# Kernel tuning notes

Hardware: AMD Instinct MI355X
Metric: run time of the kernel (lower is better)

The kernel has to match this reference:

```python
import math
import jax, jax.numpy as jnp
from jax import lax
import numpy as np


D_MODEL = 2048
BATCH = 4
SEQ = 4096
DEPTH = 4
DEC_BATCH = 8
DEC_SEQ = 4096

HYENA_WIDTH = 1024
HYENA_ORDER = 2
FILTER_HIDDEN = 64
N_BANDS = 16
FILTER_FEAT = 1 + 2 * N_BANDS
FAST_DECAY_PCT = 0.3
SLOW_DECAY_PCT = 1.5
DECAY_TARGET = 1e-2
ATTN_GROUPS = ((128, 1), (512, 4), (2048, 16))
N_GROUPS = len(ATTN_GROUPS)
HEADS_PER_GROUP = 8
HEAD_DIM = 64
N_ATTN_HEADS = N_GROUPS * HEADS_PER_GROUP
ATTN_WIDTH = N_ATTN_HEADS * HEAD_DIM
ATTN_OUT = HEADS_PER_GROUP * HEAD_DIM
REL_BUCKETS = 32
REL_MAX_DIST = 1024
D_FF = 5632
NORM_EPS = 1e-6
N_MOD = 6
IN_COLS = 3 * HYENA_WIDTH + 3 * ATTN_WIDTH + 2 * D_MODEL
NEG_INF = -1e30


def rms_norm(x, g):
    xf = x.astype(jnp.float32)
    y = xf * lax.rsqrt(jnp.mean(xf * xf, axis=-1, keepdims=True) + NORM_EPS)
    return (y * g.astype(jnp.float32)).astype(x.dtype)


def dwconv3(x, w, b):
    xp = jnp.pad(x, ((0, 0), (1, 1), (0, 0)))
    return xp[:, :-2] * w[0] + xp[:, 1:-1] * w[1] + xp[:, 2:] * w[2] + b


def hyena_filters(L, w1, b1, fr1, w2, b2, fr2, w3):
    f32 = jnp.float32
    t = jnp.linspace(0.0, 1.0, L, dtype=f32)[:, None]
    pos = jnp.arange(L, dtype=f32)[:, None]
    bands = jnp.linspace(1e-4, N_BANDS - 1, N_BANDS, dtype=f32)[None, :]
    ang = (2.0 * math.pi / L) * pos * bands
    feat = jnp.concatenate([t, jnp.cos(ang), -jnp.sin(ang)], axis=-1)
    h = jnp.sin(fr1.astype(f32) * (feat @ w1.astype(f32) + b1.astype(f32)))
    h = jnp.sin(fr2.astype(f32) * (h @ w2.astype(f32) + b2.astype(f32)))
    h = (h @ w3.astype(f32)).reshape(L, 2, HYENA_ORDER, HYENA_WIDTH)
    max_decay = math.log(DECAY_TARGET) / FAST_DECAY_PCT
    min_decay = math.log(DECAY_TARGET) / SLOW_DECAY_PCT
    deltas = jnp.abs(jnp.linspace(min_decay, max_decay, HYENA_WIDTH, dtype=f32))
    h = h * jnp.exp(-t * deltas)[:, None, None, :]
    k2 = jnp.concatenate([h[:, 0], jnp.zeros((1, HYENA_ORDER, HYENA_WIDTH), f32), h[:0:-1, 1]], axis=0)
    k2 = k2 / jnp.sum(jnp.abs(k2), axis=0, keepdims=True)
    return jnp.fft.rfft(k2, axis=0)


def hyena_mix(u, conv_w, conv_b, K, hy_bias):
    L = u.shape[1]
    f32 = jnp.float32
    uc = dwconv3(u, conv_w, conv_b).astype(f32)
    v, x1, x2 = jnp.split(uc, 3, axis=-1)
    bias = hy_bias.astype(f32)
    z = v
    for o, xg in enumerate((x1, x2)):
        y = jnp.fft.irfft(jnp.fft.rfft(z, n=2 * L, axis=1) * K[None, :, o, :], n=2 * L, axis=1)[:, :L]
        z = xg * (y + bias[o] * z)
    return z.astype(u.dtype)


def t5_bucket(rel):
    nb = REL_BUCKETS // 2
    ret = (rel > 0).astype(np.int32) * nb
    n = np.abs(rel)
    max_exact = nb // 2
    large = max_exact + (np.log(np.maximum(n, 1) / max_exact) / np.log(REL_MAX_DIST / max_exact)
                         * (nb - max_exact)).astype(np.int32)
    large = np.minimum(large, nb - 1)
    return ret + np.where(n < max_exact, n, large)


def dilated_group_attn(q, k, v, rel_bias_g, dil, n_side):
    B, L, H, E = q.shape
    blk = n_side
    chunk = dil * blk
    Lp = -(-L // chunk) * chunk
    M = Lp // dil
    nb = M // blk

    def to_classes(a):
        a = jnp.pad(a, ((0, 0), (0, Lp - L), (0, 0), (0, 0)))
        return a.reshape(B, M, dil, H, E).transpose(0, 2, 3, 1, 4)

    def windows(a):
        a = jnp.pad(a, ((0, 0), (0, 0), (0, 0), (blk, blk), (0, 0))).reshape(B, dil, H, nb + 2, blk, E)
        return jnp.concatenate([a[:, :, :, :-2], a[:, :, :, 1:-1], a[:, :, :, 2:]], axis=4)

    qb = to_classes(q).reshape(B, dil, H, nb, blk, E)
    kw = windows(to_classes(k))
    vw = windows(to_classes(v)).astype(jnp.float32)

    qq = np.arange(blk)[:, None]
    kk = np.arange(3 * blk)[None, :]
    j = kk - blk - qq
    band = np.abs(j) <= n_side
    pos = np.arange(Lp).reshape(M, dil).T
    valid = np.pad(pos < L, ((0, 0), (blk, blk))).reshape(dil, nb + 2, blk)
    kvalid = np.concatenate([valid[:, :-2], valid[:, 1:-1], valid[:, 2:]], axis=2)
    mask = band[None, None] & kvalid[:, :, None, :]
    bias = jnp.transpose(rel_bias_g[t5_bucket(j * dil)], (2, 0, 1)).astype(jnp.float32)

    s = jnp.einsum('bdhnqe,bdhnke->bdhnqk', qb, kw, preferred_element_type=jnp.float32) / math.sqrt(E)
    s = jnp.where(mask[None, :, None], s + bias[None, None, :, None], NEG_INF)
    m = jnp.max(s, axis=-1, keepdims=True)
    p = jnp.exp(s - m)
    den = jnp.sum(p, axis=-1, keepdims=True)
    o = jnp.einsum('bdhnqk,bdhnke->bdhnqe', p, vw) / den
    lse = (m + jnp.log(den))[..., 0]
    o = o.reshape(B, dil, H, M, E).transpose(0, 3, 1, 2, 4).reshape(B, Lp, H, E)[:, :L]
    lse = lse.reshape(B, dil, H, M).transpose(0, 3, 1, 2).reshape(B, Lp, H)[:, :L]
    return o, lse


def dilated_attention(qkv, rel_bias):
    B, L, _ = qkv.shape
    q, k, v = [a.reshape(B, L, N_GROUPS, HEADS_PER_GROUP, HEAD_DIM) for a in jnp.split(qkv, 3, axis=-1)]
    outs, lses = [], []
    for g, (window, dil) in enumerate(ATTN_GROUPS):
        n_side = (window // 2) // dil
        o, lse = dilated_group_attn(q[:, :, g], k[:, :, g], v[:, :, g],
                                    rel_bias[:, g * HEADS_PER_GROUP:(g + 1) * HEADS_PER_GROUP], dil, n_side)
        outs.append(o)
        lses.append(lse)
    wts = jax.nn.softmax(jnp.stack(lses, axis=2), axis=2)
    o = jnp.sum(wts[..., None] * jnp.stack(outs, axis=2), axis=2)
    return o.reshape(B, L, ATTN_OUT).astype(qkv.dtype)


def encoder_trunk(x, c, p):
    L = x.shape[1]
    cs = jax.nn.silu(c)
    for l in range(DEPTH):
        mod = cs @ p['ada_w'][l] + p['ada_b'][l]
        sh1, sc1, g1, sh2, sc2, g2 = jnp.split(mod[:, None, :], N_MOD, axis=-1)
        h = rms_norm(x, p['norm1_g'][l]) * (1 + sc1) + sh1
        u = h @ p['w_in'][l]
        u_hy, u_at, u_gate = jnp.split(u, [3 * HYENA_WIDTH, 3 * HYENA_WIDTH + 3 * ATTN_WIDTH], axis=-1)
        K = hyena_filters(L, p['filt_w1'][l], p['filt_b1'][l], p['filt_freq1'][l],
                          p['filt_w2'][l], p['filt_b2'][l], p['filt_freq2'][l], p['filt_w3'][l])
        y_hy = hyena_mix(u_hy, p['hy_conv_w'][l], p['hy_conv_b'][l], K, p['hy_bias'][l])
        y_at = dilated_attention(u_at, p['rel_bias'])
        g_hy, g_at = jnp.split(jax.nn.sigmoid(u_gate + p['b_gate'][l]), 2, axis=-1)
        merged = g_hy * (y_hy @ p['w_br_hy'][l]) + g_at * (y_at @ p['w_br_attn'][l])
        x = x + g1 * (merged @ p['w_out'][l])
        h = rms_norm(x, p['norm2_g'][l]) * (1 + sc2) + sh2
        a, gt = jnp.split(h @ p['ffn_up'][l], 2, axis=-1)
        gt = dwconv3(gt, p['ffn_conv_w'][l], p['ffn_conv_b'][l])
        x = x + g2 * ((jax.nn.silu(gt) * a) @ p['ffn_down'][l])
    return rms_norm(x, p['final_g'])


def setup_inputs(seed: int = 0) -> dict:
    key = jax.random.key(seed)
    ks = jax.random.split(key, 32)
    f32 = jnp.float32

    def nrm(k, shape, scale):
        return scale * jax.random.normal(k, shape, f32)

    D, HW = D_MODEL, HYENA_WIDTH
    return {
        'x_prompt': nrm(ks[0], (BATCH, SEQ, D), 1.0),
        'x_sample': nrm(ks[1], (DEC_BATCH, DEC_SEQ, D), 1.0),
        'c_prompt': nrm(ks[2], (BATCH, D), 1.0),
        'c_sample': nrm(ks[3], (DEC_BATCH, D), 1.0),
        'ada_w': nrm(ks[4], (DEPTH, D, N_MOD * D), 0.5 * D ** -0.5),
        'ada_b': nrm(ks[5], (DEPTH, N_MOD * D), 0.02),
        'norm1_g': 1.0 + nrm(ks[6], (DEPTH, D), 0.01),
        'w_in': nrm(ks[7], (DEPTH, D, IN_COLS), D ** -0.5),
        'b_gate': nrm(ks[8], (DEPTH, 2 * D), 0.01),
        'hy_conv_w': nrm(ks[9], (DEPTH, 3, 3 * HW), 3 ** -0.5),
        'hy_conv_b': nrm(ks[10], (DEPTH, 3 * HW), 0.01),
        'filt_w1': nrm(ks[11], (DEPTH, FILTER_FEAT, FILTER_HIDDEN), FILTER_FEAT ** -0.5),
        'filt_b1': nrm(ks[12], (DEPTH, FILTER_HIDDEN), 0.01),
        'filt_freq1': 1.0 + nrm(ks[13], (DEPTH, FILTER_HIDDEN), 0.01),
        'filt_w2': nrm(ks[14], (DEPTH, FILTER_HIDDEN, FILTER_HIDDEN), FILTER_HIDDEN ** -0.5),
        'filt_b2': nrm(ks[15], (DEPTH, FILTER_HIDDEN), 0.01),
        'filt_freq2': 1.0 + nrm(ks[16], (DEPTH, FILTER_HIDDEN), 0.01),
        'filt_w3': nrm(ks[17], (DEPTH, FILTER_HIDDEN, 2 * HYENA_ORDER * HW), FILTER_HIDDEN ** -0.5),
        'hy_bias': nrm(ks[18], (DEPTH, HYENA_ORDER, HW), 0.5),
        'rel_bias': nrm(ks[19], (REL_BUCKETS, N_ATTN_HEADS), 0.5),
        'w_br_hy': nrm(ks[20], (DEPTH, HW, D), HW ** -0.5),
        'w_br_attn': nrm(ks[21], (DEPTH, ATTN_OUT, D), ATTN_OUT ** -0.5),
        'w_out': nrm(ks[22], (DEPTH, D, D), D ** -0.5),
        'norm2_g': 1.0 + nrm(ks[23], (DEPTH, D), 0.01),
        'ffn_up': nrm(ks[24], (DEPTH, D, 2 * D_FF), D ** -0.5),
        'ffn_conv_w': nrm(ks[25], (DEPTH, 3, D_FF), 3 ** -0.5),
        'ffn_conv_b': nrm(ks[26], (DEPTH, D_FF), 0.01),
        'ffn_down': nrm(ks[27], (DEPTH, D_FF, D), D_FF ** -0.5),
        'final_g': 1.0 + nrm(ks[28], (D,), 0.01),
    }


def reference(x_prompt, x_sample, c_prompt, c_sample, ada_w, ada_b, norm1_g, w_in, b_gate,
              hy_conv_w, hy_conv_b, filt_w1, filt_b1, filt_freq1, filt_w2, filt_b2, filt_freq2,
              filt_w3, hy_bias, rel_bias, w_br_hy, w_br_attn, w_out, norm2_g, ffn_up,
              ffn_conv_w, ffn_conv_b, ffn_down, final_g):
    params = {
        'ada_w': ada_w, 'ada_b': ada_b, 'norm1_g': norm1_g, 'w_in': w_in, 'b_gate': b_gate,
        'hy_conv_w': hy_conv_w, 'hy_conv_b': hy_conv_b, 'filt_w1': filt_w1, 'filt_b1': filt_b1,
        'filt_freq1': filt_freq1, 'filt_w2': filt_w2, 'filt_b2': filt_b2, 'filt_freq2': filt_freq2,
        'filt_w3': filt_w3, 'hy_bias': hy_bias, 'rel_bias': rel_bias, 'w_br_hy': w_br_hy,
        'w_br_attn': w_br_attn, 'w_out': w_out, 'norm2_g': norm2_g, 'ffn_up': ffn_up,
        'ffn_conv_w': ffn_conv_w, 'ffn_conv_b': ffn_conv_b, 'ffn_down': ffn_down, 'final_g': final_g,
    }
    y_prompt = encoder_trunk(x_prompt, c_prompt, params)
    y_sample = encoder_trunk(x_sample, c_sample, params)
    return (y_prompt, y_sample)
```

## Files before the change

kernel.hip:

```cpp
#include <hip/hip_runtime.h>
#include <cstdio>
#include <cstdint>
#define DEV __device__ __forceinline__
#define DEVCONST __device__
#define LAS __attribute__((address_space(3)))
#define SYNC() __syncthreads()
#define F2U(x) __float_as_uint(x)
#define U2F(x) __uint_as_float(x)
#define BITCAST(T, v) __builtin_bit_cast(T, v)
#define EXP2(x) __builtin_amdgcn_exp2f(x)
#define LOG2(x) __builtin_amdgcn_logf(x)
#define SINCOSPI(x, s, c) do { const float hx_ = 0.5f * (x); *(s) = __builtin_amdgcn_sinf(hx_); *(c) = __builtin_amdgcn_cosf(hx_); } while (0)
__device__ __forceinline__ float shfl_from(float v, int src_lane) { return __builtin_bit_cast(float, __builtin_amdgcn_ds_bpermute(src_lane << 2, __builtin_bit_cast(int, v))); }
#define SHFL_XOR3(v, m, lane) shfl_from((v), (lane) ^ (m))
#define MFMA32(a, b, c) __builtin_amdgcn_mfma_f32_32x32x16_bf16((a), (b), (c), 0, 0, 0)
#define OPAQUE_I(x) asm volatile("" : "+v"(x))
constexpr int D_ = 2048, SEQ = 4096, NSEQ = 12, DEPTH_ = 4, CHS = 4  , NCHUNK = 3, MROWS = CHS * SEQ  ;
constexpr int HW_ = 1024, AW_ = 1536, AO_ = 512, DFF_ = 5632, INC_ = 11776, NMOD_ = 6;
constexpr int NA_ = 4608  , NB_ = 7168  ;
constexpr int FFTN = 8192, FPAD = FFTN + FFTN / 16  ;
constexpr int NTHR = 512;

typedef unsigned short bf16_t;
typedef short bf16x8 __attribute__((ext_vector_type(8)));
// ... 762 lines not shown
    static constexpr bool PERM = true, AFTER_DRAIN = false; static constexpr int PMODE = 1, KSPLIT = 0;
    const bf16_t* QKG; bf16_t* MB; int goff;
    __device__ __forceinline__ void operator()(const f32x4 (&acc)[2][2][4][2], const Unit& u, int wr, int wc, int fr, int fq) const {
        const int row0 = u.pm * BM + wr * 64 + fr, col0 = u.pn * BM + wc * 32 + 8 * fq;
#pragma unroll
        for (int ai = 0; ai < 2; ++ai) {
            u32x4 gtv[4][2], mbv[4][2];
#pragma unroll
            for (int m = 0; m < 4; ++m) { const size_t row = (size_t)(row0 + ai * HALF + m * 16);
#pragma unroll
                for (int bj = 0; bj < 2; ++bj) { const int col = col0 + bj * HALF;
                    gtv[m][bj] = *(const u32x4*)(QKG + row * 7168 + goff + col);
                    if (ADD) mbv[m][bj] = *(const u32x4*)(MB + row * 2048 + col); } }
#pragma unroll
            for (int m = 0; m < 4; ++m) { const size_t row = (size_t)(row0 + ai * HALF + m * 16);
#pragma unroll
                for (int bj = 0; bj < 2; ++bj) { const int col = col0 + bj * HALF;
                    const u32x4 gt = gtv[m][bj];
                    f32x4 v0 = acc[ai][bj][m][0], v1 = acc[ai][bj][m][1];
                    v0[0] *= bflo(gt.x); v0[1] *= bfhi(gt.x); v0[2] *= bflo(gt.y); v0[3] *= bfhi(gt.y); v1[0] *= bflo(gt.z); v1[1] *= bfhi(gt.z); v1[2] *= bflo(gt.w); v1[3] *= bfhi(gt.w);
                    if (ADD) { const u32x4 mb = mbv[m][bj];
                        v0[0] += bflo(mb.x); v0[1] += bfhi(mb.x); v0[2] += bflo(mb.y); v0[3] += bfhi(mb.y); v1[0] += bflo(mb.z); v1[1] += bfhi(mb.z); v1[2] += bflo(mb.w); v1[3] += bfhi(mb.w); }
                    u32x4 w; w.x = cvt_pk_bf16(v0[0], v0[1]); w.y = cvt_pk_bf16(v0[2], v0[3]); w.z = cvt_pk_bf16(v1[0], v1[1]); w.w = cvt_pk_bf16(v1[2], v1[3]);
                    *(u32x4*)(MB + row * 2048 + col) = w; } }
        }
    }
};
struct EpiRes {
    static constexpr bool PERM = false, AFTER_DRAIN = false; static constexpr int PMODE = 0, KSPLIT = 0;
    const float* xold; float* xnew; const float* gate;
    __device__ __forceinline__ void operator()(const f32x4 (&acc)[2][2][4][2], const Unit& u, int wr, int wc, int fr, int fq) const {
        const int row0 = u.pm * BM + wr * 64 + fr, col0 = u.pn * BM + wc * 32 + 4 * fq;
        const float* gp = gate + (size_t)(u.pm >> 4) * 12288 + col0;
        f32x4 gv[2][2];
#pragma unroll
        for (int bj = 0; bj < 2; ++bj)
#pragma unroll
            for (int n = 0; n < 2; ++n) gv[bj][n] = *(const f32x4*)(gp + bj * HALF + n * 16);
#pragma unroll
        for (int ai = 0; ai < 2; ++ai) {
            f32x4 xo[4][2][2];
#pragma unroll
            for (int m = 0; m < 4; ++m) { const size_t off = (size_t)(row0 + ai * HALF + m * 16) * 2048 + col0;
#pragma unroll
                for (int bj = 0; bj < 2; ++bj)
#pragma unroll
                    for (int n = 0; n < 2; ++n) xo[m][bj][n] = *(const f32x4*)(xold + off + bj * HALF + n * 16); }
#pragma unroll
            for (int m = 0; m < 4; ++m) { const size_t off = (size_t)(row0 + ai * HALF + m * 16) * 2048 + col0;
#pragma unroll
                for (int bj = 0; bj < 2; ++bj)
#pragma unroll
                    for (int n = 0; n < 2; ++n) *(f32x4*)(xnew + off + bj * HALF + n * 16) = xo[m][bj][n] + gv[bj][n] * acc[ai][bj][m][n]; }
        }
    }
};
struct EpiPlain {
    static constexpr bool PERM = true, AFTER_DRAIN = false; static constexpr int PMODE = 1, KSPLIT = 0;
    bf16_t* O; int ldc;
    __device__ __forceinline__ void operator()(const f32x4 (&acc)[2][2][4][2], const Unit& u, int wr, int wc, int fr, int fq) const {
        const int row0 = u.pm * BM + wr * 64 + fr, col0 = u.pn * BM + wc * 32 + 8 * fq;
#pragma unroll
        for (int ai = 0; ai < 2; ++ai)
#pragma unroll
            for (int m = 0; m < 4; ++m) { bf16_t* rowp = O + (size_t)(row0 + ai * HALF + m * 16) * ldc + col0;
#pragma unroll
                for (int bj = 0; bj < 2; ++bj) { const f32x4 v0 = acc[ai][bj][m][0], v1 = acc[ai][bj][m][1];
                    u32x4 w; w.x = cvt_pk_bf16(v0[0], v0[1]); w.y = cvt_pk_bf16(v0[2], v0[3]); w.z = cvt_pk_bf16(v1[0], v1[1]); w.w = cvt_pk_bf16(v1[2], v1[3]);
                    *(u32x4*)(rowp + bj * HALF) = w; } }
    }
};

struct EpiUpCG {
    static constexpr bool PERM = true, AFTER_DRAIN = false; static constexpr int PMODE = 1, KSPLIT = 0;
    bf16_t* ACT; bf16_t* GB; const float* cw; const float* cb;
    __device__ __forceinline__ void operator()(const f32x4 (&acc)[2][2][4][2], const Unit& u, int wr, int wc, int fr, int fq) const {
        const int row0 = u.pm * BM + wr * 64 + fr, ch0 = u.pn * 128 + wc * 32 + 8 * fq;
        const int lane = fq * 16 + fr, lup = (lane & 48) | ((lane - 1) & 15), ldn = (lane & 48) | ((lane + 1) & 15);
        f32x4 w0[2], w1[2], w2[2], bb[2];
#pragma unroll
        for (int n = 0; n < 2; ++n) { w0[n] = *(const f32x4*)(cw + ch0 + 4 * n); w1[n] = *(const f32x4*)(cw + 5632 + ch0 + 4 * n); w2[n] = *(const f32x4*)(cw + 11264 + ch0 + 4 * n); bb[n] = *(const f32x4*)(cb + ch0 + 4 * n); }
#pragma unroll
        for (int ai = 0; ai < 2; ++ai) {
            unsigned op[4][2][2];
#pragma unroll
            for (int n = 0; n < 2; ++n)
#pragma unroll
                for (int ep = 0; ep < 2; ++ep) {
                    float ov[4][2];
#pragma unroll
                    for (int eh = 0; eh < 2; ++eh) { const int e = 2 * ep + eh;
                        float R[4], L[4];
#pragma unroll
                        for (int m = 0; m < 4; ++m) { R[m] = shfl_from(acc[ai][1][m][n][e], lup); L[m] = shfl_from(acc[ai][1][m][n][e], ldn); }
#pragma unroll
                        for (int m = 0; m < 4; ++m) {
                            const float up = (fr == 0) ? R[m > 0 ? m - 1 : 0] : R[m];
                            const float dn = (fr == 15) ? L[m < 3 ? m + 1 : 3] : L[m];
                            const float x = up * w0[n][e] + acc[ai][1][m][n][e] * w1[n][e] + dn * w2[n][e] + bb[n][e];
                            const float s = x * sigmoid_f(x);
                            const bool edge = (m == 0 && fr == 0) || (m == 3 && fr == 15);
                            ov[m][eh] = edge ? acc[ai][0][m][n][e] : s * acc[ai][0][m][n][e];
                        } }
#pragma unroll
                    for (int m = 0; m < 4; ++m) op[m][n][ep] = cvt_pk_bf16(ov[m][0], ov[m][1]);
                    __builtin_amdgcn_sched_barrier(0);
// ... 230 lines not shown

__device__ __forceinline__ void xcd_barrier(const XcdBarrier& b, const bool leader) {
    asm volatile("s_waitcnt vmcnt(0)" ::: "memory");
    __syncthreads();
    if (leader) {
        unsigned* bar = b.bar;
        __builtin_amdgcn_s_waitcnt(0);
        unsigned nloc = b.st[0], nx = b.st[1];
        if (nloc == 0u) { xcd_barrier_complete(bar, b.x, nloc, nx); b.st[0] = nloc; b.st[1] = nx; }
        const unsigned old = xb_add(&bar[XB_XSUB(b.x)], 1u);
        const unsigned gen = old / nloc;
        if (old + 1u == (gen + 1u) * nloc) {
            __builtin_amdgcn_fence(__ATOMIC_RELEASE, "agent");
            asm volatile("s_waitcnt vmcnt(0)" ::: "memory");
            const unsigned og = xb_add(&bar[XB_TOP], 1u);
            const unsigned tg = og / nx;
            if (og + 1u == (tg + 1u) * nx) xb_add(&bar[XB_TOPGEN], 1u);
            else XB_SPIN(xb_ld(&bar[XB_TOPGEN]) == tg, bar);
            __builtin_amdgcn_fence(__ATOMIC_ACQUIRE, "agent");
            xb_add(&bar[XB_XGEN(b.x)], 1u);
            asm volatile("s_waitcnt vmcnt(0)" ::: "memory");
        } else {
            XB_SPIN(xb_ld(&bar[XB_XGEN(b.x)]) == gen, bar);
            __builtin_amdgcn_fence(__ATOMIC_ACQUIRE, "agent");
            asm volatile("s_waitcnt vmcnt(0)" ::: "memory");
        }
    }
    __syncthreads();
}


constexpr size_t MiB = 1u << 20;
constexpr size_t WS_CTL = 0, CTL_ZERO_BYTES = 1 * MiB;
constexpr size_t WS_MOD = 1 * MiB;
constexpr size_t WS_H2F = 4 * MiB;
constexpr size_t WS_KF = 8 * MiB;
constexpr size_t WS_WIN = 136 * MiB;
constexpr size_t WS_WUP = 320 * MiB;
constexpr size_t WS_WDN = 496 * MiB;
constexpr size_t WS_WOUT = 584 * MiB;
constexpr size_t WS_WBH = 616 * MiB;
constexpr size_t WS_HB = 640 * MiB;
constexpr size_t WS_YHT = 704 * MiB;
constexpr size_t WS_YH = 736 * MiB;
constexpr size_t WS_MB = 784 * MiB;
constexpr size_t WS_ACT = 944 * MiB;
constexpr size_t WS_UT = 848 * MiB;
constexpr size_t WS_VT = 944 * MiB;
constexpr size_t WS_QKG = 992 * MiB;
constexpr size_t WS_OG = 1216 * MiB;
constexpr size_t WS_LSE = 1264 * MiB;
constexpr size_t WS_GB = 848 * MiB;
constexpr size_t WS_HB2 = 1266 * MiB;
constexpr size_t WS_END = 1330 * MiB;
constexpr int CW_BAR = 4096;
constexpr int LDS_BYTES = 147456, MISC_OFF = 139264;
constexpr int N_PHASES = 1 + DEPTH_ * 2 + 1 + DEPTH_ * NCHUNK * 9 + 1;

#ifndef PG8_ALIGN
#define PG8_ALIGN true
#endif
struct Args { const float* in[29]; float* out; unsigned char* ws; int ph_lo, ph_hi; };

using pg8::bflo; using pg8::bfhi;
__device__ __forceinline__ float wave_sum(float v, int lane) {
#pragma unroll
    for (int o = 1; o < 64; o <<= 1) v += shfl_from(v, lane ^ o);
    return v;
}
__device__ __forceinline__ void transpose_item(const float* W, int K, int N, bf16_t* WT, int k0, int n0, int drow0, LAS float* scr, int lane) {
#pragma unroll 8
    for (int i = 0; i < 32; ++i) { const int kk = 2 * i + (lane >> 5); scr[kk * 33 + (lane & 31)] = W[(size_t)(k0 + kk) * N + n0 + (lane & 31)]; }
    asm volatile("s_waitcnt lgkmcnt(0)" ::: "memory");
    const int c = lane & 7;
#pragma unroll
    for (int j = 0; j < 4; ++j) { const int n = (lane >> 3) + 8 * j; const LAS float* s = scr + (8 * c) * 33 + n;
        u32x4 o; o.x = pk2(s[0 * 33], s[1 * 33]); o.y = pk2(s[2 * 33], s[3 * 33]); o.z = pk2(s[4 * 33], s[5 * 33]); o.w = pk2(s[6 * 33], s[7 * 33]);
        *(u32x4*)(WT + (size_t)(drow0 + n) * K + k0 + 8 * c) = o; }
    asm volatile("s_waitcnt lgkmcnt(0)" ::: "memory");
}
__device__ __forceinline__ int win_dest_row(int n0) {
    if (n0 < 3072) return n0;
    if (n0 < 4608) return n0 + 1536;
    if (n0 < 6144) return n0 + 1536;
    if (n0 < 7680) return n0 - 3072;
    return n0;
}
__device__ __forceinline__ int wup_dest_row(int n0) {
    const int j = (n0 < 5632) ? n0 : n0 - 5632; return (j >> 7) * 256 + ((n0 < 5632) ? 0 : 128) + (j & 127);
}
__device__ __forceinline__ void prologue_phase(const __attribute__((address_space(4))) Args* Ap, LAS unsigned char* lds, int vcu, int G, int tid) {
    const int lane = tid & 63, wave = tid >> 6;
    unsigned char* ws = Ap->ws;
    {
        LAS float* scr = (LAS float*)(lds + wave * 16384);
        const int gw = vcu * 8 + wave, NGW = G * 8;
        constexpr int I_IN = 32 * 368, I_UP = 32 * 352, I_DN = 88 * 64, I_OUT = 32 * 64, I_BH = 16 * 64, I_BA = 8 * 64, I_L = I_IN + I_UP + I_DN + I_OUT + I_BH + I_BA;
        for (int it = gw; it < DEPTH_ * I_L; it += NGW) {
            const int l = it / I_L; int r = it % I_L;
            if (r < I_IN) { const int kb = r / 368, nb = r % 368; transpose_item(Ap->in[7] + (size_t)l * 2048 * 11776, 2048, 11776, (bf16_t*)(ws + WS_WIN) + (size_t)l * 11776 * 2048, 64 * kb, 32 * nb, win_dest_row(32 * nb), scr, lane); continue; } r -= I_IN;
            if (r < I_UP) { const int kb = r / 352, nb = r % 352; transpose_item(Ap->in[24] + (size_t)l * 2048 * 11264, 2048, 11264, (bf16_t*)(ws + WS_WUP) + (size_t)l * 11264 * 2048, 64 * kb, 32 * nb, wup_dest_row(32 * nb), scr, lane); continue; } r -= I_UP;
            if (r < I_DN) { const int kb = r / 64, nb = r % 64; transpose_item(Ap->in[27] + (size_t)l * 5632 * 2048, 5632, 2048, (bf16_t*)(ws + WS_WDN) + (size_t)l * 2048 * 5632, 64 * kb, 32 * nb, 32 * nb, scr, lane); continue; } r -= I_DN;
            if (r < I_OUT) { const int kb = r / 64, nb = r % 64; transpose_item(Ap->in[22] + (size_t)l * 2048 * 2048, 2048, 2048, (bf16_t*)(ws + WS_WOUT) + (size_t)l * 2048 * 2048, 64 * kb, 32 * nb, 32 * nb, scr, lane); continue; } r -= I_OUT;
            if (r < I_BH) { const int kb = r / 64, nb = r % 64; transpose_item(Ap->in[20] + (size_t)l * 1024 * 2048, 1536, 2048, (bf16_t*)(ws + WS_WBH) + (size_t)l * 2048 * 1536, 64 * kb, 32 * nb, 32 * nb, scr, lane); continue; } r -= I_BH;
            { const int kb = r / 64, nb = r % 64; transpose_item(Ap->in[21] + (size_t)l * 512 * 2048, 1536, 2048, (bf16_t*)(ws + WS_WBH) + (size_t)l * 2048 * 1536 + 1024, 64 * kb, 32 * nb, 32 * nb, scr, lane); }
        }
    }
    __syncthreads();
    {
        LAS float* cs = (LAS float*)lds;
        LAS float* red = (LAS float*)(lds + 98304);
        bool loaded = false;
        for (int unit = vcu; unit < DEPTH_ * 192; unit += G) {
            if (!loaded) {
                for (int i = tid; i < 12 * 2048; i += NTHR) { const int b = i >> 11, k = i & 2047; const float c = (b < 4) ? Ap->in[2][b * 2048 + k] : Ap->in[3][(b - 4) * 2048 + k]; cs[i] = c / (1.0f + __expf(-c)); }
                loaded = true; __syncthreads();
            }
            const int l = unit / 192, j = (unit % 192) * 64 + lane;
            const float* wp = Ap->in[4] + ((size_t)l * 2048 + wave * 256) * 12288 + j;
            float acc[12];
#pragma unroll
            for (int b = 0; b < 12; ++b) acc[b] = 0.f;
#pragma unroll 4
            for (int k = 0; k < 256; ++k) { const float w = wp[(size_t)k * 12288];
#pragma unroll
                for (int b = 0; b < 12; ++b) acc[b] += w * cs[b * 2048 + wave * 256 + k]; }
#pragma unroll
            for (int b = 0; b < 12; ++b) red[(wave * 12 + b) * 64 + lane] = acc[b];
            __syncthreads();
            for (int i = tid; i < 12 * 64; i += NTHR) { const int b = i >> 6, jj = i & 63; float s = 0.f;
#pragma unroll
                for (int w = 0; w < 8; ++w) s += red[(w * 12 + b) * 64 + jj];
                const int col = (unit % 192) * 64 + jj;
                ((float*)(ws + WS_MOD))[((size_t)l * 12 + b) * 12288 + col] = s + Ap->in[5][l * 12288 + col]; }
            __syncthreads();
        }
    }
}
__device__ __forceinline__ void norm_phase(const float* x, bf16_t* hout, const float* gn, const float* modb  , int sh_off, int sc_off, int gw, int NGW, int lane) {
    int curb = -1; f32x4 gs[8], sh[8];
    for (int row = gw; row < MROWS; row += NGW) {
        const int b = row >> 12;
        if (b != curb) { curb = b;
#pragma unroll
            for (int j = 0; j < 8; ++j) { const int col = 4 * lane + 256 * j; const f32x4 g = *(const f32x4*)(gn + col), sc = *(const f32x4*)(modb + (size_t)b * 12288 + sc_off + col);
                gs[j] = g * (sc + 1.0f); sh[j] = *(const f32x4*)(modb + (size_t)b * 12288 + sh_off + col); } }
        const f32x4* xr = (const f32x4*)(x + (size_t)row * 2048) + lane;
        f32x4 v[8]; float ss = 0.f;
#pragma unroll
        for (int j = 0; j < 8; ++j) { v[j] = xr[64 * j]; ss += (v[j].x * v[j].x + v[j].y * v[j].y) + (v[j].z * v[j].z + v[j].w * v[j].w); }
        const float rstd = 1.0f / sqrtf(wave_sum(ss, lane) * (1.0f / 2048.0f) + 1e-6f);
        u32x2* o8 = (u32x2*)(hout + (size_t)row * 2048) + lane;
#pragma unroll
        for (int j = 0; j < 8; ++j) { const f32x4 y = v[j] * rstd * gs[j] + sh[j]; u32x2 w; w.x = pk2(y.x, y.y); w.y = pk2(y.z, y.w); o8[64 * j] = w; }
    }
}
__device__ __forceinline__ void final_norm_phase(float* x, const float* gn, int gw, int NGW, int lane) {
    f32x4 gs[8];
#pragma unroll
    for (int j = 0; j < 8; ++j) gs[j] = *(const f32x4*)(gn + 4 * lane + 256 * j);
    for (int row = gw; row < NSEQ * SEQ; row += NGW) {
        f32x4* xr = (f32x4*)(x + (size_t)row * 2048) + lane;
        f32x4 v[8]; float ss = 0.f;
#pragma unroll
        for (int j = 0; j < 8; ++j) { v[j] = xr[64 * j]; ss += (v[j].x * v[j].x + v[j].y * v[j].y) + (v[j].z * v[j].z + v[j].w * v[j].w); }
        const float rstd = 1.0f / sqrtf(wave_sum(ss, lane) * (1.0f / 2048.0f) + 1e-6f);
#pragma unroll
        for (int j = 0; j < 8; ++j) xr[64 * j] = v[j] * rstd * gs[j];
    }
}
__device__ __forceinline__ void transpose_yh_tile(int tile, const bf16_t* YHT, bf16_t* YH, LAS bf16_t* scr, int lane) {
    const int b = tile >> 10, ct = (tile >> 6) & 15, tt = tile & 63, c0 = ct * 64, t0 = tt * 64;
#pragma unroll
    for (int i = 0; i < 8; ++i) { const int row = (lane >> 3) + 8 * i, ch = lane & 7;
        const u32x4 v = *(const u32x4*)(YHT + ((size_t)(b * 1024 + c0 + row)) * 4096 + t0 + 8 * ch);
        LAS bf16_t* d = scr + row * 66 + 8 * ch;
        d[0] = (bf16_t)(v.x & 0xffffu); d[1] = (bf16_t)(v.x >> 16); d[2] = (bf16_t)(v.y & 0xffffu); d[3] = (bf16_t)(v.y >> 16);
        d[4] = (bf16_t)(v.z & 0xffffu); d[5] = (bf16_t)(v.z >> 16); d[6] = (bf16_t)(v.w & 0xffffu); d[7] = (bf16_t)(v.w >> 16); }
    asm volatile("s_waitcnt lgkmcnt(0)" ::: "memory");
    bf16_t* orow = YH + ((size_t)(b * 4096 + t0 + lane)) * 1536 + c0;
#pragma unroll
    for (int j = 0; j < 8; ++j) { u32x4 w; unsigned q[4];
#pragma unroll
        for (int e = 0; e < 4; ++e) q[e] = (unsigned)scr[(8 * j + 2 * e) * 66 + lane] | ((unsigned)scr[(8 * j + 2 * e + 1) * 66 + lane] << 16);
        w.x = q[0]; w.y = q[1]; w.z = q[2]; w.w = q[3]; *(u32x4*)(orow + 8 * j) = w; }
    asm volatile("s_waitcnt lgkmcnt(0)" ::: "memory");
}
__device__ __forceinline__ void cg_fix_item(int idx, bf16_t* ACT, const bf16_t* GB, const float* cw, const float* cb) {
    const int col = (idx % 704) * 8, rs = idx / 704, side = rs & 1, grp = rs >> 1, row = grp * 64 + (side ? 63 : 0), t = row & 4095;
    const bf16_t* gb = GB + (size_t)grp * 4 * 5632 + col;
    u32x4 gm = (u32x4){0u, 0u, 0u, 0u}, gp = (u32x4){0u, 0u, 0u, 0u}, g0;
    if (side == 0) { g0 = *(const u32x4*)gb; gp = *(const u32x4*)(gb + 5632); if (t > 0) gm = *(const u32x4*)(gb - 5632); }
    else { gm = *(const u32x4*)(gb + 2 * 5632); g0 = *(const u32x4*)(gb + 3 * 5632); if (t < 4095) gp = *(const u32x4*)(gb + 4 * 5632); }
    bf16_t* ap = ACT + (size_t)row * 5632 + col;
    const u32x4 a = *(const u32x4*)ap;
    const f32x4 w0a = *(const f32x4*)(cw + col), w0b = *(const f32x4*)(cw + col + 4), w1a = *(const f32x4*)(cw + 5632 + col), w1b = *(const f32x4*)(cw + 5632 + col + 4);
    const f32x4 w2a = *(const f32x4*)(cw + 11264 + col), w2b = *(const f32x4*)(cw + 11264 + col + 4), ba = *(const f32x4*)(cb + col), bb = *(const f32x4*)(cb + col + 4);
    float w0[8] = {w0a.x, w0a.y, w0a.z, w0a.w, w0b.x, w0b.y, w0b.z, w0b.w}, w1[8] = {w1a.x, w1a.y, w1a.z, w1a.w, w1b.x, w1b.y, w1b.z, w1b.w};
    float w2[8] = {w2a.x, w2a.y, w2a.z, w2a.w, w2b.x, w2b.y, w2b.z, w2b.w}, bs[8] = {ba.x, ba.y, ba.z, ba.w, bb.x, bb.y, bb.z, bb.w};
    u32x4 o;
#pragma unroll
    for (int i = 0; i < 4; ++i) {
        const float xl = bflo(gm[i]) * w0[2 * i] + bflo(g0[i]) * w1[2 * i] + bflo(gp[i]) * w2[2 * i] + bs[2 * i];
        const float xh = bfhi(gm[i]) * w0[2 * i + 1] + bfhi(g0[i]) * w1[2 * i + 1] + bfhi(gp[i]) * w2[2 * i + 1] + bs[2 * i + 1];
        const float sl = xl / (1.0f + __expf(-xl)), shh = xh / (1.0f + __expf(-xh));
        o[i] = pk2(sl * bflo(a[i]), shh * bfhi(a[i]));
    }
    *(u32x4*)ap = o;
}

typedef const __attribute__((address_space(4))) Args* kargs_t;
__global__ void __launch_bounds__(512, 2) mega_fwd(Args args) {
    extern __shared__ __attribute__((aligned(16))) unsigned char lds_raw[];
    LAS unsigned char* lds = (LAS unsigned char*)lds_raw;
    const int G = gridDim.x, bx = blockIdx.x, vcu = (G % 8 == 0) ? (bx % 8) * (G / 8) + bx / 8 : bx, NGW = G * 8;
    const int lo = args.ph_lo, hi = args.ph_hi;
    const int wave_s = __builtin_amdgcn_readfirstlane(threadIdx.x >> 6);
    {
        volatile LAS unsigned* MISC = (volatile LAS unsigned*)(lds + MISC_OFF);
        for (int u = threadIdx.x; u < (LDS_BYTES - MISC_OFF) / 4; u += NTHR) MISC[u] = 0u;
        __syncthreads();
    }
    XcdBarrier bar; bar.bar = (unsigned*)(args.ws + WS_CTL) + CW_BAR; bar.x = 0; bar.st = nullptr;
    if (hi - lo > 1) bar = xcd_barrier_post((unsigned*)(args.ws + WS_CTL) + CW_BAR, (volatile LAS unsigned*)(lds + MISC_OFF) + 8);
#ifndef NOBAR_PASSES
#define NOBAR_PASSES 0
#endif
    int pc = 0;
#define IS_T0() ({ int t0_; asm volatile("v_mbcnt_lo_u32_b32 %0, -1, 0\n\tv_mbcnt_hi_u32_b32 %0, -1, %0" : "=v"(t0_)); (t0_ | wave_s) == 0; })
#define PH_IN (pc >= lo && pc < hi)
#define PH_CTX int ptid; asm volatile("v_mbcnt_lo_u32_b32 %0, -1, 0\n\tv_mbcnt_hi_u32_b32 %0, -1, %0" : "=v"(ptid)); ptid |= (wave_s << 6); const int plane = ptid & 63, pwave = __builtin_amdgcn_readfirstlane(ptid >> 6), pgw = vcu * 8 + pwave; (void)plane; (void)pgw; \
    kargs_t ap = (kargs_t)__builtin_amdgcn_kernarg_segment_ptr(); asm volatile("" : "+s"(ap)); unsigned char* const pws = ap->ws; (void)pws; int pl = l, pch = ch; asm volatile("" : "+s"(pl), "+s"(pch)); (void)pl; (void)pch;
#ifndef DUP_MASK
#define DUP_MASK 0
#endif
#ifndef DUP_REP
#define DUP_REP 2
#endif
#ifndef DUP_BAR
#define DUP_BAR 0
#endif
#define DUP(bit) for (int rep_ = 0; rep_ < (((DUP_MASK) & (bit)) ? (DUP_REP) : 1); (void)(((DUP_BAR) && ((DUP_MASK) & (bit)) && rep_ + 1 < (DUP_REP)) ? (xcd_barrier(bar, IS_T0()), 0) : 0), ++rep_)
#ifndef BAR_REP
#define BAR_REP 1
#endif
#define PH_END do { if (pc >= lo && pc + 1 < hi && pass_ == (NOBAR_PASSES)) { for (int br_ = 0; br_ < (BAR_REP); ++br_) xcd_barrier(bar, IS_T0()); } ++pc; } while (0)
#define WSP(T, off) ((T*)(pws + (off)))
#define XO_PTR (ap->out + (size_t)pch * MROWS * 2048)
#define XIN0_PTR ((pch == 0) ? ap->in[0] : ap->in[1] + (size_t)(pch - 1) * MROWS * 2048)
#define MODB_PTR (WSP(const float, WS_MOD) + ((size_t)pl * 12 + pch * 4) * 12288)
#define HB_CUR (((pl * NCHUNK + pch) & 1) ? WSP(bf16_t, WS_HB2) : WSP(bf16_t, WS_HB))

    for (int pass_ = 0; pass_ <= (NOBAR_PASSES); ++pass_) {
    pc = 0;
    if (pass_ > 0 && pass_ == (NOBAR_PASSES)) xcd_barrier(bar, IS_T0());
    { const int l = 0, ch = 0; if (PH_IN) DUP(512) { PH_CTX prologue_phase(ap, lds, vcu, G, ptid); __syncthreads(); } }
    PH_END;
    for (int l = 0; l < DEPTH_; ++l) {
        { const int ch = 0;
          if (PH_IN) DUP(1024) { PH_CTX int pvcu = vcu; asm volatile("" : "+s"(pvcu)); for (int u = pvcu; u < 512; u += G) filt_hidden_unit(u, ap->in[11] + pl * 33 * 64, ap->in[12] + pl * 64, ap->in[13] + pl * 64, ap->in[14] + pl * 64 * 64, ap->in[15] + pl * 64, ap->in[16] + pl * 64, WSP(float, WS_H2F), (LAS float*)lds, ptid); }
          PH_END;
          if (PH_IN) DUP(2048) { PH_CTX int pvcu = vcu; asm volatile("" : "+s"(pvcu)); for (int c2 = pvcu; c2 < 512; c2 += G) filt_channel_unit2(2 * c2, WSP(const float, WS_H2F), ap->in[17] + (size_t)pl * 64 * 4096, WSP(unsigned, WS_KF), lds, ptid); }
          PH_END; }
        for (int ch = 0; ch < NCHUNK; ++ch) {
            if (l == 0 && ch == 0) {
                if (PH_IN) { PH_CTX norm_phase(XIN0_PTR, WSP(bf16_t, WS_HB), ap->in[6], MODB_PTR, 0, 2048, pgw, NGW, plane); }
                PH_END;
            }
            if (PH_IN) DUP(2) {
                { PH_CTX const bf16_t* Win = WSP(const bf16_t, WS_WIN) + (size_t)pl * 11776 * 2048;
                  pg8::Gemm g{Win, HB_CUR, 3584, MROWS, 2048}; pg8::StaticOrder S; S.init(3584, MROWS, G, bx); pg8::EpiG1a<0> E{WSP(bf16_t, WS_UT), WSP(bf16_t, WS_VT)};
                  pg8::gemm_phase<pg8::EpiG1a<0>, pg8::StaticOrder, PG8_ALIGN, true>(lds, g, S, E, ptid); }
                { PH_CTX const bf16_t* Win = WSP(const bf16_t, WS_WIN) + (size_t)pl * 11776 * 2048 + (size_t)3584 * 2048;
                  pg8::Gemm g{Win, HB_CUR, 512, MROWS, 2048}; pg8::StaticOrder S; S.init(512, MROWS, G, (bx + G / 2) % G); pg8::EpiG1a<1> E{WSP(bf16_t, WS_UT), WSP(bf16_t, WS_VT)};
                  pg8::gemm_phase<pg8::EpiG1a<1>, pg8::StaticOrder, PG8_ALIGN, true>(lds, g, S, E, ptid); }
                { PH_CTX const bf16_t* Win = WSP(const bf16_t, WS_WIN) + (size_t)pl * 11776 * 2048 + (size_t)4096 * 2048;
                  pg8::Gemm g{Win, HB_CUR, 512, MROWS, 2048}; pg8::StaticOrder S; S.init(512, MROWS, G, bx); pg8::EpiG1a<2> E{WSP(bf16_t, WS_UT), WSP(bf16_t, WS_VT)};
                  pg8::gemm_phase<pg8::EpiG1a<2>, pg8::StaticOrder, PG8_ALIGN, true>(lds, g, S, E, ptid); }
                { PH_CTX const bf16_t* Win = WSP(const bf16_t, WS_WIN) + (size_t)pl * 11776 * 2048;
                  pg8::Gemm g{HB_CUR, Win + (size_t)NA_ * 2048, MROWS, NB_, 2048}; pg8::StaticOrder S; S.init(MROWS, NB_, G, bx); pg8::EpiG1b E{WSP(bf16_t, WS_QKG), ap->in[8] + pl * 4096};
                  pg8::gemm_phase<pg8::EpiG1b, pg8::StaticOrder, PG8_ALIGN, true>(lds, g, S, E, ptid); }
                if (l * NCHUNK + ch + 1 < DEPTH_ * NCHUNK) {
                    PH_CTX
                    const int itn = pl * NCHUNK + pch + 1, ln = itn / NCHUNK, chn = itn % NCHUNK;
                    const bool split = (G == 256);
                    if (!split || bx >= 128) {
                        const int lw = (split ? bx - 128 : bx) * 8 + pwave, nlw = (split ? 128 : G) * 8;
                        const float* xs = (ln == 0) ? ((chn == 0) ? ap->in[0] : ap->in[1] + (size_t)(chn - 1) * MROWS * 2048) : ap->out + (size_t)chn * MROWS * 2048;
                        norm_phase(xs, (itn & 1) ? WSP(bf16_t, WS_HB2) : WSP(bf16_t, WS_HB), ap->in[6] + ln * 2048, WSP(const float, WS_MOD) + ((size_t)ln * 12 + chn * 4) * 12288, 0, 2048, lw, nlw, plane);
                    }
                }
            }
            PH_END;
            if (PH_IN) {
                DUP(4) { PH_CTX
                  hyena_units(vcu, G, WSP(const bf16_t, WS_UT), WSP(bf16_t, WS_YHT), WSP(const unsigned, WS_KF), ap->in[9] + pl * 3 * 3072, ap->in[10] + pl * 3072, ap->in[18] + pl * 2048, lds, ptid, rep_ < (DUP_REP) - 1 && ((DUP_MASK) & 4));
                  __syncthreads(); }
                DUP(8) { PH_CTX
                  attn_bias_table((LAS float*)(lds + AT_TAB_OFF), ap->in[19], ptid);
                  attn_units(vcu, G, 4 * 24 * 16, WSP(const bf16_t, WS_QKG), WSP(const bf16_t, WS_VT), WSP(bf16_t, WS_OG), WSP(float, WS_LSE), lds, ptid);
                  __syncthreads(); }
            }
            PH_END;
            if (PH_IN) DUP(16) {
                PH_CTX
                for (int tile = pgw; tile < 4096; tile += NGW) transpose_yh_tile(tile, WSP(const bf16_t, WS_YHT), WSP(bf16_t, WS_YH), (LAS bf16_t*)(lds + pwave * 8448), plane);
                for (int it = bx * NTHR + ptid; it < MROWS * 64; it += G * NTHR) attn_combine_item(it, WSP(const bf16_t, WS_OG), WSP(const float, WS_LSE), WSP(bf16_t, WS_YH), 1536, 1024);
                __syncthreads();
            }
            PH_END;
            if (PH_IN) DUP(32) { PH_CTX pg8::Gemm g{WSP(const bf16_t, WS_YH), WSP(const bf16_t, WS_WBH) + (size_t)pl * 2048 * 1536, MROWS, 2048, 1536}; pg8::StaticOrder S; S.init(MROWS, 2048, G, bx);
                pg8::EpiG2M E{WSP(const bf16_t, WS_QKG), WSP(bf16_t, WS_MB)};
                pg8::gemm_phase<pg8::EpiG2M, pg8::StaticOrder, PG8_ALIGN, true>(lds, g, S, E, ptid); }
            PH_END;
            if (PH_IN) DUP(4096) { PH_CTX pg8::Gemm g{WSP(const bf16_t, WS_MB), WSP(const bf16_t, WS_WOUT) + (size_t)pl * 2048 * 2048, MROWS, 2048, 2048}; pg8::StaticOrder S; S.init(MROWS, 2048, G, bx);
                pg8::EpiRes E{(pl == 0) ? XIN0_PTR : XO_PTR, (((DUP_MASK) & 4096) && rep_ < (DUP_REP) - 1) ? WSP(float, WS_ACT) : XO_PTR, MODB_PTR + 2 * 2048};
                pg8::gemm_phase<pg8::EpiRes, pg8::StaticOrder, PG8_ALIGN, true>(lds, g, S, E, ptid); }
            PH_END;
            if (PH_IN) DUP(64) { PH_CTX norm_phase(XO_PTR, HB_CUR, ap->in[23] + pl * 2048, MODB_PTR, 3 * 2048, 4 * 2048, pgw, NGW, plane); }
            PH_END;
            if (PH_IN) DUP(128) { PH_CTX pg8::Gemm g{HB_CUR, WSP(const bf16_t, WS_WUP) + (size_t)pl * 11264 * 2048, MROWS, 11264, 2048}; pg8::StaticOrder S; S.init(MROWS, 11264, G, bx); pg8::EpiUpCG E{WSP(bf16_t, WS_ACT), WSP(bf16_t, WS_GB), ap->in[25] + (size_t)pl * 3 * 5632, ap->in[26] + pl * 5632};
                pg8::gemm_phase<pg8::EpiUpCG, pg8::StaticOrder, PG8_ALIGN, true>(lds, g, S, E, ptid); }
            PH_END;
            if (PH_IN) { PH_CTX for (int it = bx * NTHR + ptid; it < 256 * 2 * 704; it += G * NTHR) cg_fix_item(it, WSP(bf16_t, WS_ACT), WSP(const bf16_t, WS_GB), ap->in[25] + (size_t)pl * 3 * 5632, ap->in[26] + pl * 5632); }
            PH_END;
            if (PH_IN) DUP(8192) { PH_CTX pg8::Gemm g{WSP(const bf16_t, WS_ACT), WSP(const bf16_t, WS_WDN) + (size_t)pl * 2048 * 5632, MROWS, 2048, 5632}; pg8::StaticOrder S; S.init(MROWS, 2048, G, bx);
                pg8::EpiRes E{XO_PTR, (((DUP_MASK) & 8192) && rep_ < (DUP_REP) - 1) ? WSP(float, WS_YHT) : XO_PTR, MODB_PTR + 5 * 2048};
                pg8::gemm_phase<pg8::EpiRes, pg8::StaticOrder, PG8_ALIGN, true>(lds, g, S, E, ptid); }
            PH_END;
        }
    }
    { const int l = 0, ch = 0; if (PH_IN) { PH_CTX final_norm_phase(ap->out, ap->in[28], pgw, NGW, plane); } }
    PH_END;
    }
#undef PH_IN
#undef PH_CTX
#undef PH_END
#undef DUP
}

#ifndef MK_LAUNCH_PER_PHASE
#define MK_LAUNCH_PER_PHASE 0
#endif
extern "C" void kernel_launch(void* const* d_in, const int* in_sizes, int n_in, void* d_out, int out_size, void* d_ws, size_t ws_size, hipStream_t stream) {
    static int grid = 0;
    if (grid == 0) {
        if (n_in != 29 || out_size != NSEQ * SEQ * 2048 || ws_size < WS_END) { fprintf(stderr, "kernel_launch: unexpected sizes n_in %d out %d ws %zu\n", n_in, out_size, ws_size); grid = -1; return; }
        int dev = 0, cus = 0, per_cu = 0;
        if (hipGetDevice(&dev) != hipSuccess || hipDeviceGetAttribute(&cus, hipDeviceAttributeMultiprocessorCount, dev) != hipSuccess) { grid = -1; return; }
        if (hipFuncSetAttribute((const void*)mega_fwd, hipFuncAttributeMaxDynamicSharedMemorySize, LDS_BYTES) != hipSuccess) { fprintf(stderr, "kernel_launch: hipFuncSetAttribute failed\n"); grid = -1; return; }
        if (hipOccupancyMaxActiveBlocksPerMultiprocessor(&per_cu, (const void*)mega_fwd, 512, LDS_BYTES) != hipSuccess || per_cu < 1) fprintf(stderr, "kernel_launch: occupancy query says %d\n", per_cu);
        (void)hipGetLastError();
        grid = cus;
    }
    if (grid < 0) return;
    (void)hipMemsetAsync((char*)d_ws + WS_CTL, 0, CTL_ZERO_BYTES, stream);
    Args a{};
    for (int i = 0; i < 29; ++i) a.in[i] = (const float*)d_in[i];
    a.out = (float*)d_out; a.ws = (unsigned char*)d_ws;
#if MK_LAUNCH_PER_PHASE
    for (int p = 0; p < N_PHASES; ++p) { a.ph_lo = p; a.ph_hi = p + 1; hipLaunchKernelGGL(mega_fwd, dim3(grid), dim3(512), LDS_BYTES, stream, a); }
#else
    a.ph_lo = 0; a.ph_hi = N_PHASES; hipLaunchKernelGGL(mega_fwd, dim3(grid), dim3(512), LDS_BYTES, stream, a);
#endif
}
```

Baseline: 27.19 ms.

## Store residual stream in bf16 workspace instead of fp32 output buffer

The residual activations move out of the fp32 output buffer into a new bf16 workspace region. The residual-add GEMM epilogues, the per-layer RMS norms and the final norm now read and write bf16, with fp32 arithmetic inside. The first layer's out-projection epilogue still reads the fp32 input, and the final norm writes fp32 to the output. This roughly halves the global-memory traffic of the residual read-modify-write and norm passes, at the cost of rounding the residual to bf16 after every block and a larger workspace.

```diff
diff --git a/kernel.hip b/kernel.hip
--- a/kernel.hip
+++ b/kernel.hip
@@ -838,6 +838,55 @@
                 for (int bj = 0; bj < 2; ++bj)
 #pragma unroll
                     for (int n = 0; n < 2; ++n) *(f32x4*)(xnew + off + bj * HALF + n * 16) = xo[m][bj][n] + gv[bj][n] * acc[ai][bj][m][n]; }
+        }
+    }
+};
+template <bool F32IN> struct EpiResB {
+    static constexpr bool PERM = true, AFTER_DRAIN = false; static constexpr int PMODE = 1, KSPLIT = 0;
+    const float* xin; const bf16_t* xold; bf16_t* xnew; const float* gate;
+    __device__ __forceinline__ void operator()(const f32x4 (&acc)[2][2][4][2], const Unit& u, int wr, int wc, int fr, int fq) const {
+        const int row0 = u.pm * BM + wr * 64 + fr, col0 = u.pn * BM + wc * 32 + 8 * fq;
+        const float* gp = gate + (size_t)(u.pm >> 4) * 12288 + col0;
+        f32x4 gv[2][2];
+#pragma unroll
+        for (int bj = 0; bj < 2; ++bj)
+#pragma unroll
+            for (int n = 0; n < 2; ++n) gv[bj][n] = *(const f32x4*)(gp + bj * HALF + n * 4);
+        if constexpr (F32IN) {
+#pragma unroll
+            for (int ai = 0; ai < 2; ++ai) {
+                f32x4 xo[4][2][2];
+#pragma unroll
+                for (int m = 0; m < 4; ++m) { const size_t off = (size_t)(row0 + ai * HALF + m * 16) * 2048 + col0;
+#pragma unroll
+                    for (int bj = 0; bj < 2; ++bj)
+#pragma unroll
+                        for (int n = 0; n < 2; ++n) xo[m][bj][n] = *(const f32x4*)(xin + off + bj * HALF + n * 4); }
+#pragma unroll
+                for (int m = 0; m < 4; ++m) { const size_t off = (size_t)(row0 + ai * HALF + m * 16) * 2048 + col0;
+#pragma unroll
+                    for (int bj = 0; bj < 2; ++bj) { const f32x4 v0 = xo[m][bj][0] + gv[bj][0] * acc[ai][bj][m][0], v1 = xo[m][bj][1] + gv[bj][1] * acc[ai][bj][m][1];
+                        u32x4 w; w.x = cvt_pk_bf16(v0[0], v0[1]); w.y = cvt_pk_bf16(v0[2], v0[3]); w.z = cvt_pk_bf16(v1[0], v1[1]); w.w = cvt_pk_bf16(v1[2], v1[3]);
+                        *(u32x4*)(xnew + off + bj * HALF) = w; } }
+            }
+        } else {
+            u32x4 xo[2][4][2];
+#pragma unroll
+            for (int ai = 0; ai < 2; ++ai)
+#pragma unroll
+                for (int m = 0; m < 4; ++m) { const size_t off = (size_t)(row0 + ai * HALF + m * 16) * 2048 + col0;
+#pragma unroll
+                    for (int bj = 0; bj < 2; ++bj) xo[ai][m][bj] = *(const u32x4*)(xold + off + bj * HALF); }
+#pragma unroll
+            for (int ai = 0; ai < 2; ++ai)
+#pragma unroll
+                for (int m = 0; m < 4; ++m) { const size_t off = (size_t)(row0 + ai * HALF + m * 16) * 2048 + col0;
+#pragma unroll
+                    for (int bj = 0; bj < 2; ++bj) { const u32x4 o = xo[ai][m][bj]; const f32x4 a0 = acc[ai][bj][m][0], a1 = acc[ai][bj][m][1], g0 = gv[bj][0], g1 = gv[bj][1];
+                        u32x4 w;
+                        w.x = cvt_pk_bf16(bflo(o.x) + g0[0] * a0[0], bfhi(o.x) + g0[1] * a0[1]); w.y = cvt_pk_bf16(bflo(o.y) + g0[2] * a0[2], bfhi(o.y) + g0[3] * a0[3]);
+                        w.z = cvt_pk_bf16(bflo(o.z) + g1[0] * a1[0], bfhi(o.z) + g1[1] * a1[1]); w.w = cvt_pk_bf16(bflo(o.w) + g1[2] * a1[2], bfhi(o.w) + g1[3] * a1[3]);
+                        *(u32x4*)(xnew + off + bj * HALF) = w; } }
         }
     }
 };
@@ -1174,7 +1223,8 @@
 constexpr size_t WS_LSE = 1264 * MiB;
 constexpr size_t WS_GB = 848 * MiB;
 constexpr size_t WS_HB2 = 1266 * MiB;
-constexpr size_t WS_END = 1330 * MiB;
+constexpr size_t WS_XB = 1330 * MiB;
+constexpr size_t WS_END = 1522 * MiB;
 constexpr int CW_BAR = 4096;
 constexpr int LDS_BYTES = 147456, MISC_OFF = 139264;
 constexpr int N_PHASES = 1 + DEPTH_ * 2 + 1 + DEPTH_ * NCHUNK * 9 + 1;
@@ -1259,7 +1309,7 @@
         }
     }
 }
-__device__ __forceinline__ void norm_phase(const float* x, bf16_t* hout, const float* gn, const float* modb  , int sh_off, int sc_off, int gw, int NGW, int lane) {
+template <bool XBF> __device__ __forceinline__ void norm_phase(const void* xv, bf16_t* hout, const float* gn, const float* modb  , int sh_off, int sc_off, int gw, int NGW, int lane) {
     int curb = -1; f32x4 gs[8], sh[8];
     for (int row = gw; row < MROWS; row += NGW) {
         const int b = row >> 12;
@@ -1267,28 +1317,42 @@
 #pragma unroll
             for (int j = 0; j < 8; ++j) { const int col = 4 * lane + 256 * j; const f32x4 g = *(const f32x4*)(gn + col), sc = *(const f32x4*)(modb + (size_t)b * 12288 + sc_off + col);
                 gs[j] = g * (sc + 1.0f); sh[j] = *(const f32x4*)(modb + (size_t)b * 12288 + sh_off + col); } }
-        const f32x4* xr = (const f32x4*)(x + (size_t)row * 2048) + lane;
         f32x4 v[8]; float ss = 0.f;
-#pragma unroll
-        for (int j = 0; j < 8; ++j) { v[j] = xr[64 * j]; ss += (v[j].x * v[j].x + v[j].y * v[j].y) + (v[j].z * v[j].z + v[j].w * v[j].w); }
+        if constexpr (XBF) {
+            const u32x2* xr = (const u32x2*)((const bf16_t*)xv + (size_t)row * 2048) + lane; u32x2 r[8];
+#pragma unroll
+            for (int j = 0; j < 8; ++j) r[j] = xr[64 * j];
+#pragma unroll
+            for (int j = 0; j < 8; ++j) { v[j].x = __uint_as_float(r[j].x << 16); v[j].y = __uint_as_float(r[j].x & 0xffff0000u); v[j].z = __uint_as_float(r[j].y << 16); v[j].w = __uint_as_float(r[j].y & 0xffff0000u); }
+        } else {
+            const f32x4* xr = (const f32x4*)((const float*)xv + (size_t)row * 2048) + lane;
+#pragma unroll
+            for (int j = 0; j < 8; ++j) v[j] = xr[64 * j];
+        }
+#pragma unroll
+        for (int j = 0; j < 8; ++j) ss += (v[j].x * v[j].x + v[j].y * v[j].y) + (v[j].z * v[j].z + v[j].w * v[j].w);
         const float rstd = 1.0f / sqrtf(wave_sum(ss, lane) * (1.0f / 2048.0f) + 1e-6f);
         u32x2* o8 = (u32x2*)(hout + (size_t)row * 2048) + lane;
 #pragma unroll
         for (int j = 0; j < 8; ++j) { const f32x4 y = v[j] * rstd * gs[j] + sh[j]; u32x2 w; w.x = pk2(y.x, y.y); w.y = pk2(y.z, y.w); o8[64 * j] = w; }
     }
 }
-__device__ __forceinline__ void final_norm_phase(float* x, const float* gn, int gw, int NGW, int lane) {
+__device__ __forceinline__ void final_norm_phase(const bf16_t* xb, float* out, const float* gn, int gw, int NGW, int lane) {
     f32x4 gs[8];
 #pragma unroll
     for (int j = 0; j < 8; ++j) gs[j] = *(const f32x4*)(gn + 4 * lane + 256 * j);
     for (int row = gw; row < NSEQ * SEQ; row += NGW) {
-        f32x4* xr = (f32x4*)(x + (size_t)row * 2048) + lane;
+        const u32x2* xr = (const u32x2*)(xb + (size_t)row * 2048) + lane; u32x2 r[8];
+#pragma unroll
+        for (int j = 0; j < 8; ++j) r[j] = xr[64 * j];
         f32x4 v[8]; float ss = 0.f;
 #pragma unroll
-        for (int j = 0; j < 8; ++j) { v[j] = xr[64 * j]; ss += (v[j].x * v[j].x + v[j].y * v[j].y) + (v[j].z * v[j].z + v[j].w * v[j].w); }
+        for (int j = 0; j < 8; ++j) { v[j].x = __uint_as_float(r[j].x << 16); v[j].y = __uint_as_float(r[j].x & 0xffff0000u); v[j].z = __uint_as_float(r[j].y << 16); v[j].w = __uint_as_float(r[j].y & 0xffff0000u);
+            ss += (v[j].x * v[j].x + v[j].y * v[j].y) + (v[j].z * v[j].z + v[j].w * v[j].w); }
         const float rstd = 1.0f / sqrtf(wave_sum(ss, lane) * (1.0f / 2048.0f) + 1e-6f);
-#pragma unroll
-        for (int j = 0; j < 8; ++j) xr[64 * j] = v[j] * rstd * gs[j];
+        f32x4* o = (f32x4*)(out + (size_t)row * 2048) + lane;
+#pragma unroll
+        for (int j = 0; j < 8; ++j) o[64 * j] = v[j] * rstd * gs[j];
     }
 }
 __device__ __forceinline__ void transpose_yh_tile(int tile, const bf16_t* YHT, bf16_t* YH, LAS bf16_t* scr, int lane) {
@@ -1368,7 +1432,7 @@
 #endif
 #define PH_END do { if (pc >= lo && pc + 1 < hi && pass_ == (NOBAR_PASSES)) { for (int br_ = 0; br_ < (BAR_REP); ++br_) xcd_barrier(bar, IS_T0()); } ++pc; } while (0)
 #define WSP(T, off) ((T*)(pws + (off)))
-#define XO_PTR (ap->out + (size_t)pch * MROWS * 2048)
+#define XO_PTR (WSP(bf16_t, WS_XB) + (size_t)pch * MROWS * 2048)
 #define XIN0_PTR ((pch == 0) ? ap->in[0] : ap->in[1] + (size_t)(pch - 1) * MROWS * 2048)
 #define MODB_PTR (WSP(const float, WS_MOD) + ((size_t)pl * 12 + pch * 4) * 12288)
 #define HB_CUR (((pl * NCHUNK + pch) & 1) ? WSP(bf16_t, WS_HB2) : WSP(bf16_t, WS_HB))
@@ -1386,7 +1450,7 @@
           PH_END; }
         for (int ch = 0; ch < NCHUNK; ++ch) {
             if (l == 0 && ch == 0) {
-                if (PH_IN) { PH_CTX norm_phase(XIN0_PTR, WSP(bf16_t, WS_HB), ap->in[6], MODB_PTR, 0, 2048, pgw, NGW, plane); }
+                if (PH_IN) { PH_CTX norm_phase<false>(XIN0_PTR, WSP(bf16_t, WS_HB), ap->in[6], MODB_PTR, 0, 2048, pgw, NGW, plane); }
                 PH_END;
             }
             if (PH_IN) DUP(2) {
@@ -1408,8 +1472,9 @@
                     const bool split = (G == 256);
                     if (!split || bx >= 128) {
                         const int lw = (split ? bx - 128 : bx) * 8 + pwave, nlw = (split ? 128 : G) * 8;
-                        const float* xs = (ln == 0) ? ((chn == 0) ? ap->in[0] : ap->in[1] + (size_t)(chn - 1) * MROWS * 2048) : ap->out + (size_t)chn * MROWS * 2048;
-                        norm_phase(xs, (itn & 1) ? WSP(bf16_t, WS_HB2) : WSP(bf16_t, WS_HB), ap->in[6] + ln * 2048, WSP(const float, WS_MOD) + ((size_t)ln * 12 + chn * 4) * 12288, 0, 2048, lw, nlw, plane);
+                        bf16_t* hn = (itn & 1) ? WSP(bf16_t, WS_HB2) : WSP(bf16_t, WS_HB); const float* mb = WSP(const float, WS_MOD) + ((size_t)ln * 12 + chn * 4) * 12288;
+                        if (ln == 0) norm_phase<false>((chn == 0) ? ap->in[0] : ap->in[1] + (size_t)(chn - 1) * MROWS * 2048, hn, ap->in[6] + ln * 2048, mb, 0, 2048, lw, nlw, plane);
+                        else norm_phase<true>(WSP(bf16_t, WS_XB) + (size_t)chn * MROWS * 2048, hn, ap->in[6] + ln * 2048, mb, 0, 2048, lw, nlw, plane);
                     }
                 }
             }
@@ -1436,10 +1501,11 @@
                 pg8::gemm_phase<pg8::EpiG2M, pg8::StaticOrder, PG8_ALIGN, true>(lds, g, S, E, ptid); }
             PH_END;
             if (PH_IN) DUP(4096) { PH_CTX pg8::Gemm g{WSP(const bf16_t, WS_MB), WSP(const bf16_t, WS_WOUT) + (size_t)pl * 2048 * 2048, MROWS, 2048, 2048}; pg8::StaticOrder S; S.init(MROWS, 2048, G, bx);
-                pg8::EpiRes E{(pl == 0) ? XIN0_PTR : XO_PTR, (((DUP_MASK) & 4096) && rep_ < (DUP_REP) - 1) ? WSP(float, WS_ACT) : XO_PTR, MODB_PTR + 2 * 2048};
-                pg8::gemm_phase<pg8::EpiRes, pg8::StaticOrder, PG8_ALIGN, true>(lds, g, S, E, ptid); }
+                bf16_t* xn = (((DUP_MASK) & 4096) && rep_ < (DUP_REP) - 1) ? WSP(bf16_t, WS_ACT) : XO_PTR;
+                if (pl == 0) { pg8::EpiResB<true> E{XIN0_PTR, nullptr, xn, MODB_PTR + 2 * 2048}; pg8::gemm_phase<pg8::EpiResB<true>, pg8::StaticOrder, PG8_ALIGN, true>(lds, g, S, E, ptid); }
+                else { pg8::EpiResB<false> E{nullptr, XO_PTR, xn, MODB_PTR + 2 * 2048}; pg8::gemm_phase<pg8::EpiResB<false>, pg8::StaticOrder, PG8_ALIGN, true>(lds, g, S, E, ptid); } }
             PH_END;
-            if (PH_IN) DUP(64) { PH_CTX norm_phase(XO_PTR, HB_CUR, ap->in[23] + pl * 2048, MODB_PTR, 3 * 2048, 4 * 2048, pgw, NGW, plane); }
+            if (PH_IN) DUP(64) { PH_CTX norm_phase<true>(XO_PTR, HB_CUR, ap->in[23] + pl * 2048, MODB_PTR, 3 * 2048, 4 * 2048, pgw, NGW, plane); }
             PH_END;
             if (PH_IN) DUP(128) { PH_CTX pg8::Gemm g{HB_CUR, WSP(const bf16_t, WS_WUP) + (size_t)pl * 11264 * 2048, MROWS, 11264, 2048}; pg8::StaticOrder S; S.init(MROWS, 11264, G, bx); pg8::EpiUpCG E{WSP(bf16_t, WS_ACT), WSP(bf16_t, WS_GB), ap->in[25] + (size_t)pl * 3 * 5632, ap->in[26] + pl * 5632};
                 pg8::gemm_phase<pg8::EpiUpCG, pg8::StaticOrder, PG8_ALIGN, true>(lds, g, S, E, ptid); }
@@ -1447,12 +1513,12 @@
             if (PH_IN) { PH_CTX for (int it = bx * NTHR + ptid; it < 256 * 2 * 704; it += G * NTHR) cg_fix_item(it, WSP(bf16_t, WS_ACT), WSP(const bf16_t, WS_GB), ap->in[25] + (size_t)pl * 3 * 5632, ap->in[26] + pl * 5632); }
             PH_END;
             if (PH_IN) DUP(8192) { PH_CTX pg8::Gemm g{WSP(const bf16_t, WS_ACT), WSP(const bf16_t, WS_WDN) + (size_t)pl * 2048 * 5632, MROWS, 2048, 5632}; pg8::StaticOrder S; S.init(MROWS, 2048, G, bx);
-                pg8::EpiRes E{XO_PTR, (((DUP_MASK) & 8192) && rep_ < (DUP_REP) - 1) ? WSP(float, WS_YHT) : XO_PTR, MODB_PTR + 5 * 2048};
-                pg8::gemm_phase<pg8::EpiRes, pg8::StaticOrder, PG8_ALIGN, true>(lds, g, S, E, ptid); }
+                pg8::EpiResB<false> E{nullptr, XO_PTR, (((DUP_MASK) & 8192) && rep_ < (DUP_REP) - 1) ? WSP(bf16_t, WS_YHT) : XO_PTR, MODB_PTR + 5 * 2048};
+                pg8::gemm_phase<pg8::EpiResB<false>, pg8::StaticOrder, PG8_ALIGN, true>(lds, g, S, E, ptid); }
             PH_END;
         }
     }
-    { const int l = 0, ch = 0; if (PH_IN) { PH_CTX final_norm_phase(ap->out, ap->in[28], pgw, NGW, plane); } }
+    { const int l = 0, ch = 0; if (PH_IN) { PH_CTX final_norm_phase(WSP(const bf16_t, WS_XB), ap->out, ap->in[28], pgw, NGW, plane); } }
     PH_END;
     }
 #undef PH_IN
```

After: 26.28 ms. 3.3% less time.
